# Kernel optimization log

Measured on AMD Instinct MI355X. Metric: run time of the kernel, lower is better.

Reference implementation:

```python
"""Two layers of a bidirectional hybrid encoder trunk with parallel head groups.

Each layer: pre-RMSNorm -> one combined input projection whose columns are
partitioned between (A) a Fourier token-mixing group (4 channel groups of 64)
and (B) a multi-head latent attention group (6 heads, low-rank q / kv latents,
decoupled shared rotary key, per-head QK RMSNorm, non-causal softmax over all
positions). Each group's output gets a branch RMSNorm, the two are concatenated
(256 + 768 = 1024) and mapped by one output projection into the residual.
Then pre-RMSNorm -> squared-ReLU MLP (hidden 4 * D_MODEL) -> residual.

Inputs: x (BATCH, SEQ, D_MODEL) float32, positions (BATCH, SEQ) int32,
per-layer parameters stacked on a leading DEPTH axis.
Output: (BATCH, SEQ, D_MODEL).
"""
import math
import jax, jax.numpy as jnp
from jax import lax

D_MODEL = 1024
BATCH = 16
SEQ = 2048
DEPTH = 2

F_GROUPS = 4
F_GROUP_DIM = 64
F_WIDTH = F_GROUPS * F_GROUP_DIM
N_HEADS = 6
Q_LORA = 256
KV_LORA = 256
QK_NOPE = 128
QK_ROPE = 64
V_DIM = 128
QK_DIM = QK_NOPE + QK_ROPE
A_WIDTH = N_HEADS * V_DIM
MIX_WIDTH = F_WIDTH + A_WIDTH
IN_WIDTH = F_WIDTH + Q_LORA + KV_LORA + QK_ROPE
ROPE_BASE = 10000.0
Q_BLOCK = 128
MAX_POS_OFFSET = 1024
D_FF = 4 * D_MODEL
EPS = 1e-6


def rms_norm(x, g):
    xf = x.astype(jnp.float32)
    y = xf * lax.rsqrt(jnp.mean(xf * xf, axis=-1, keepdims=True) + EPS)
    return (y * g.astype(jnp.float32)).astype(x.dtype)


def rotary_tables(positions):
    half = QK_ROPE // 2
    inv_freq = ROPE_BASE ** (-jnp.arange(half, dtype=jnp.float32) / half)
    ang = positions.astype(jnp.float32)[..., None] * inv_freq
    return jnp.cos(ang)[:, :, None, :], jnp.sin(ang)[:, :, None, :]


def apply_rotary(x, cos, sin):
    xf = x.astype(jnp.float32)
    x1, x2 = jnp.split(xf, 2, axis=-1)
    out = jnp.concatenate([x1 * cos - x2 * sin, x2 * cos + x1 * sin], axis=-1)
    return out.astype(x.dtype)


def fourier_mixer(u, w_fourier):
    b, s, _ = u.shape
    ug = u.reshape(b, s, F_GROUPS, F_GROUP_DIM).astype(jnp.float32)
    fr = jnp.real(jnp.fft.fft2(ug, axes=(1, 3), norm='ortho'))
    y = jnp.einsum('bsgc,gcd->bsgd', fr, w_fourier.astype(jnp.float32))
    return y.reshape(b, s, F_WIDTH).astype(u.dtype)


def dense_attention(q, k, v):
    b, s, h, dk = q.shape
    dv = v.shape[-1]
    nblk = s // Q_BLOCK
    scale = 1.0 / math.sqrt(dk)
    kf = jnp.transpose(k, (0, 2, 1, 3)).astype(jnp.float32)
    vf = jnp.transpose(v, (0, 2, 1, 3)).astype(jnp.float32)
    qb = jnp.transpose(q, (0, 2, 1, 3)).reshape(b, h, nblk, Q_BLOCK, dk)
    qb = jnp.transpose(qb, (2, 0, 1, 3, 4))

    def one_block(qblk):
        scores = jnp.einsum('bhqd,bhkd->bhqk', qblk.astype(jnp.float32), kf) * scale
        probs = jax.nn.softmax(scores, axis=-1)
        return jnp.einsum('bhqk,bhkd->bhqd', probs, vf)

    o = lax.map(one_block, qb)
    o = jnp.transpose(o, (1, 0, 3, 2, 4)).reshape(b, s, h, dv)
    return o.astype(q.dtype)


def mla_mixer(c_q, c_kv, k_pe, cos, sin, q_a_g, w_q_up, kv_a_g, w_kv_up, q_norm_g, k_norm_g):
    b, s, _ = c_q.shape
    q = (rms_norm(c_q, q_a_g) @ w_q_up).reshape(b, s, N_HEADS, QK_DIM)
    kv = (rms_norm(c_kv, kv_a_g) @ w_kv_up).reshape(b, s, N_HEADS, QK_NOPE + V_DIM)
    k_nope, v = kv[..., :QK_NOPE], kv[..., QK_NOPE:]
    k_pe_h = jnp.broadcast_to(k_pe[:, :, None, :], (b, s, N_HEADS, QK_ROPE))
    k = jnp.concatenate([k_nope, k_pe_h], axis=-1)
    q = rms_norm(q, q_norm_g)
    k = rms_norm(k, k_norm_g)
    q = jnp.concatenate([q[..., :QK_NOPE], apply_rotary(q[..., QK_NOPE:], cos, sin)], axis=-1)
    k = jnp.concatenate([k[..., :QK_NOPE], apply_rotary(k[..., QK_NOPE:], cos, sin)], axis=-1)
    o = dense_attention(q, k, v)
    return o.reshape(b, s, A_WIDTH)


def setup_inputs(seed: int = 0) -> dict:
    key = jax.random.key(seed)
    ks = jax.random.split(key, 18)
    f32 = jnp.float32

    def w(k, shape, fan_in):
        return jax.random.normal(k, shape, f32) * (fan_in ** -0.5)

    def gain(k, shape):
        return 1.0 + 0.05 * jax.random.normal(k, shape, f32)

    x = jax.random.normal(ks[0], (BATCH, SEQ, D_MODEL), f32)
    offsets = jax.random.randint(ks[1], (BATCH, 1), 0, MAX_POS_OFFSET, dtype=jnp.int32)
    positions = (jnp.arange(SEQ, dtype=jnp.int32)[None, :] + offsets).astype(jnp.int32)
    return {
        'x': x,
        'positions': positions,
        'attn_norm_g': gain(ks[2], (DEPTH, D_MODEL)),
        'w_in': w(ks[3], (DEPTH, D_MODEL, IN_WIDTH), D_MODEL),
        'w_fourier': w(ks[4], (DEPTH, F_GROUPS, F_GROUP_DIM, F_GROUP_DIM), F_GROUP_DIM),
        'q_a_g': gain(ks[5], (DEPTH, Q_LORA)),
        'w_q_up': w(ks[6], (DEPTH, Q_LORA, N_HEADS * QK_DIM), Q_LORA),
        'kv_a_g': gain(ks[7], (DEPTH, KV_LORA)),
        'w_kv_up': w(ks[8], (DEPTH, KV_LORA, N_HEADS * (QK_NOPE + V_DIM)), KV_LORA),
        'q_norm_g': gain(ks[9], (DEPTH, QK_DIM)),
        'k_norm_g': gain(ks[10], (DEPTH, QK_DIM)),
        'fourier_out_g': gain(ks[11], (DEPTH, F_WIDTH)),
        'attn_out_g': gain(ks[12], (DEPTH, A_WIDTH)),
        'w_out': w(ks[13], (DEPTH, MIX_WIDTH, D_MODEL), MIX_WIDTH),
        'mlp_norm_g': gain(ks[14], (DEPTH, D_MODEL)),
        'w_mlp_in': w(ks[15], (DEPTH, D_MODEL, D_FF), D_MODEL),
        'w_mlp_out': w(ks[16], (DEPTH, D_FF, D_MODEL), D_FF),
    }


def reference(x, positions, attn_norm_g, w_in, w_fourier, q_a_g, w_q_up, kv_a_g, w_kv_up,
              q_norm_g, k_norm_g, fourier_out_g, attn_out_g, w_out, mlp_norm_g,
              w_mlp_in, w_mlp_out):
    cos, sin = rotary_tables(positions)
    splits = [F_WIDTH, F_WIDTH + Q_LORA, F_WIDTH + Q_LORA + KV_LORA]
    for l in range(DEPTH):
        h = rms_norm(x, attn_norm_g[l])
        z = h @ w_in[l]
        z_f, c_q, c_kv, k_pe = jnp.split(z, splits, axis=-1)
        y_f = rms_norm(fourier_mixer(z_f, w_fourier[l]), fourier_out_g[l])
        y_a = rms_norm(mla_mixer(c_q, c_kv, k_pe, cos, sin, q_a_g[l], w_q_up[l], kv_a_g[l],
                                 w_kv_up[l], q_norm_g[l], k_norm_g[l]), attn_out_g[l])
        x = x + jnp.concatenate([y_f, y_a], axis=-1) @ w_out[l]
        hm = rms_norm(x, mlp_norm_g[l]) @ w_mlp_in[l]
        x = x + jnp.square(jax.nn.relu(hm)) @ w_mlp_out[l]
    return x
```

## Files before the change

### kernel.hip

```cpp
#include <hip/hip_runtime.h>
#include <cstdio>
#include <cstdint>

typedef unsigned short bf16_t;
typedef short bf16x8 __attribute__((ext_vector_type(8)));
typedef float f32x4 __attribute__((ext_vector_type(4)));
typedef unsigned u32x4 __attribute__((ext_vector_type(4)));
typedef unsigned u32x2 __attribute__((ext_vector_type(2)));
#define LAS __attribute__((address_space(3)))

constexpr int BATCH = 16, SEQ = 2048, DM = 1024, T = BATCH * SEQ, DEPTH = 2;
constexpr int FW = 256, QL = 256, KVL = 256, ROPE_D = 64, NOPE = 128, VD = 128, NH = 6, QKD = 192;
constexpr int INW = 832, INWP = 1024, QUPW = NH * QKD  , QUPWP = 1280, KVUPW = NH * 256  , AW = NH * VD  , FF = 4096;
constexpr float EPS = 1e-6f;
constexpr float QSCALE = 0.07216878364870322f * 1.4426950408889634f;
constexpr float DFT_NRM = 0.0027621358640099515f;

constexpr size_t MiB = 1u << 20;
constexpr size_t WS_CTL = 0;
constexpr size_t WS_W = 1 * MiB, LW = 22 * MiB;
constexpr size_t OW_IN = 0, OW_QUP = 2 * MiB, OW_KVUP = OW_QUP + 640 * 1024, OW_OUT = OW_KVUP + 768 * 1024, OW_MI = OW_OUT + 2 * MiB, OW_MO = OW_MI + 8 * MiB, OW_Y = OW_MO + 8 * MiB;
static_assert(OW_Y + 256 * 1024 <= LW, "layer weight block");
constexpr size_t WS_F = 45 * MiB;
constexpr size_t WS_SSQX = 61 * MiB;
// ... 182 lines not shown
#undef PG8_LDB
#undef PG8_MMA
#undef PG8_WAIT_V
#undef PG8_WAIT_L
#undef PG8_BAR
#undef PG8_SCHED
}
}

namespace pg8 {
__device__ __forceinline__ unsigned cvt_pk_bf16(float lo, float hi) { unsigned r; asm volatile("v_cvt_pk_bf16_f32 %0, %1, %2" : "=v"(r) : "v"(lo), "v"(hi)); return r; }
__device__ __forceinline__ u32x4 pack8(const f32x4 a, const f32x4 b) { u32x4 w; w.x = cvt_pk_bf16(a[0], a[1]); w.y = cvt_pk_bf16(a[2], a[3]); w.z = cvt_pk_bf16(b[0], b[1]); w.w = cvt_pk_bf16(b[2], b[3]); return w; }
__device__ __forceinline__ float sum4(const f32x4 a) { return (a[0] + a[1]) + (a[2] + a[3]); }
__device__ __forceinline__ float ssq4(const f32x4 a) { return (a[0] * a[0] + a[1] * a[1]) + (a[2] * a[2] + a[3] * a[3]); }
__device__ __forceinline__ float rstd16(const float* p, float invn) { const f32x4* q = (const f32x4*)p; const f32x4 a = q[0], b = q[1], c = q[2], d = q[3]; return rsqrtf(((sum4(a) + sum4(b)) + (sum4(c) + sum4(d))) * invn + 1e-6f); }
__device__ __forceinline__ float rstd4(const float* p, float invn) { const f32x4 a = *(const f32x4*)p; return rsqrtf(sum4(a) * invn + 1e-6f); }
__device__ __forceinline__ float fq_sum(float s) { return add_xor32(add_xor16(s)); }

#define PG8_EPI_BAR() do { asm volatile("s_waitcnt lgkmcnt(0)" ::: "memory"); __builtin_amdgcn_s_barrier(); asm volatile("" ::: "memory"); } while (0)
typedef float f32x2 __attribute__((ext_vector_type(2)));
typedef unsigned u32x2 __attribute__((ext_vector_type(2)));
__device__ __forceinline__ void rstd8(float (&rs)[2][4], const float* part, int row0, float invn) {
    f32x4 t[2][4];
#pragma unroll
    for (int ai = 0; ai < 2; ++ai)
#pragma unroll
        for (int m = 0; m < 4; ++m) t[ai][m] = *(const f32x4*)(part + (size_t)(row0 + ai * HALF + m * 16) * 4);
#pragma unroll
    for (int ai = 0; ai < 2; ++ai)
#pragma unroll
        for (int m = 0; m < 4; ++m) rs[ai][m] = rsqrtf(sum4(t[ai][m]) * invn + 1e-6f);
}
struct EpiMlpIn { static constexpr bool PERM = true, AFTER_DRAIN = false; static constexpr int MIDK = 0;
    unsigned char* ws;
    __device__ __forceinline__ void operator()(const f32x4 (&acc)[2][2][4][2], const Unit& u, int wr, int wc, int fr, int fq) const {
        unsigned char* wsl; { unsigned long long w_ = (unsigned long long)ws; asm volatile("" : "+s"(w_)); wsl = (unsigned char*)(__attribute__((address_space(1))) unsigned char*)w_; }
        const float* ssqx = (const float*)(wsl + WS_SSQX); bf16_t* H = (bf16_t*)(wsl + WS_H);
        const int row0 = u.pm * BM + wr * 64 + fr, col0 = u.pn * BM + wc * 32 + 8 * fq;
        float rs[2][4]; rstd8(rs, ssqx, row0, 1.f / 1024.f);
#pragma unroll
        for (int ai = 0; ai < 2; ++ai)
#pragma unroll
            for (int m = 0; m < 4; ++m) { bf16_t* rowp = H + (size_t)(row0 + ai * HALF + m * 16) * 4096 + col0;
#pragma unroll
                for (int bj = 0; bj < 2; ++bj) { f32x4 v0 = acc[ai][bj][m][0] * rs[ai][m], v1 = acc[ai][bj][m][1] * rs[ai][m];
#pragma unroll
                    for (int i = 0; i < 4; ++i) { const float a = fmaxf(v0[i], 0.f), b = fmaxf(v1[i], 0.f); v0[i] = a * a; v1[i] = b * b; }
                    *(u32x4*)(rowp + bj * HALF) = pack8(v0, v1); } }
    }
};
template <int MIDK_> struct EpiRes { static constexpr bool PERM = true, AFTER_DRAIN = false; static constexpr int MIDK = MIDK_;
    unsigned char* ws; const float* xf; float* outf; PG8_LAS float* xch;
    __device__ __forceinline__ void midk(f32x4 (&acc)[2][2][4][2], const Unit& u, int wr, int fr) const {
        unsigned char* wsl; { unsigned long long w_ = (unsigned long long)ws; asm volatile("" : "+s"(w_)); wsl = (unsigned char*)(__attribute__((address_space(1))) unsigned char*)w_; }
        const float* ssqa = (const float*)(wsl + WS_SSQA);
#pragma unroll
        for (int ai = 0; ai < 2; ++ai)
#pragma unroll
            for (int mp = 0; mp < 2; ++mp) { f32x4 a[2], b[2];
#pragma unroll
                for (int k = 0; k < 2; ++k) { const float* q = ssqa + (size_t)(u.pm * BM + ai * HALF + wr * 64 + (2 * mp + k) * 16 + fr) * 8; a[k] = *(const f32x4*)q; b[k] = *(const f32x4*)(q + 4); }
#pragma unroll
                for (int k = 0; k < 2; ++k) { const float rs = rsqrtf((sum4(a[k]) + (b[k][0] + b[k][1])) * (1.f / 768.f) + 1e-6f);
#pragma unroll
                    for (int bj = 0; bj < 2; ++bj)
#pragma unroll
                        for (int n = 0; n < 2; ++n) acc[ai][bj][2 * mp + k][n] *= rs; }
                asm volatile("" ::: "memory"); }
    }
    __device__ __forceinline__ void operator()(const f32x4 (&acc)[2][2][4][2], const Unit& u, int wr, int wc, int fr, int fq) const {
        const int row0 = u.pm * BM + wr * 64 + fr, col0 = u.pn * BM + wc * 32 + 8 * fq;
        unsigned char* wsl; { unsigned long long w_ = (unsigned long long)ws; asm volatile("" : "+s"(w_)); wsl = (unsigned char*)(__attribute__((address_space(1))) unsigned char*)w_; }
        bf16_t* XB = (bf16_t*)(wsl + WS_XB); float* ssqx = (float*)(wsl + WS_SSQX);
        PG8_LAS float* xw = xch + (wr * 64 + fr) * 4 + wc; asm volatile("" : "+v"(xw));
#pragma unroll
        for (int ai = 0; ai < 2; ++ai) { f32x4 pre[4][2][2];
            if (xf) {
#pragma unroll
                for (int m = 0; m < 4; ++m)
#pragma unroll
                    for (int bj = 0; bj < 2; ++bj) { const float* q = xf + (size_t)(row0 + ai * HALF + m * 16) * 1024 + col0 + bj * HALF; pre[m][bj][0] = *(const f32x4*)q; pre[m][bj][1] = *(const f32x4*)(q + 4); }
// ... 31 lines not shown
        unsigned char* wsl; { unsigned long long w_ = (unsigned long long)ws; asm volatile("" : "+s"(w_)); wsl = (unsigned char*)(__attribute__((address_space(1))) unsigned char*)w_; }
        const float* ssqx = (const float*)(wsl + WS_SSQX); bf16_t *UT = (bf16_t*)(wsl + WS_UT), *CQ = (bf16_t*)(wsl + WS_CQ), *CKV = (bf16_t*)(wsl + WS_CKV), *KPER = (bf16_t*)(wsl + WS_KPE);
        float *ssqcq = (float*)(wsl + WS_SSQCQ), *ssqckv = (float*)(wsl + WS_SSQCKV), *ssqpe = (float*)(wsl + WS_SSQPE); const float* rope = (const float*)(wsl + WS_ROPE);
        const int row0 = u.pm * BM + wr * 64 + fr, c0 = wc * 32 + 8 * fq, pn = u.pn;
        float rs8[2][4]; rstd8(rs8, ssqx, row0, 1.f / 1024.f);
#pragma unroll
        for (int ai = 0; ai < 2; ++ai)
#pragma unroll
            for (int m = 0; m < 4; ++m) { const int row = row0 + ai * HALF + m * 16; const float rs = rs8[ai][m];
                if (pn == 0) { const int b = row >> 11, s = row & 2047; bf16_t* base = UT + ((size_t)(b * 256 + c0)) * 2048 + s;
#pragma unroll
                    for (int bj = 0; bj < 2; ++bj)
#pragma unroll
                        for (int n = 0; n < 2; ++n)
#pragma unroll
                            for (int i = 0; i < 4; ++i) base[(size_t)(bj * HALF + 4 * n + i) * 2048] = (bf16_t)(cvt_pk_bf16(acc[ai][bj][m][n][i] * rs, 0.f) & 0xffffu);
                } else if (pn < 3) { bf16_t* dst = (pn == 1 ? CQ : CKV) + (size_t)row * 256 + c0; float s = 0.f;
#pragma unroll
                    for (int bj = 0; bj < 2; ++bj) { const f32x4 v0 = acc[ai][bj][m][0] * rs, v1 = acc[ai][bj][m][1] * rs; *(u32x4*)(dst + bj * HALF) = pack8(v0, v1); s += ssq4(v0) + ssq4(v1); }
                    s = fq_sum(s); if (fq == 0) (pn == 1 ? ssqcq : ssqckv)[(size_t)row * 4 + wc] = s;
                } else if (wc < 2) { const int j = 16 * wc + 4 * fq; const f32x4 v0 = acc[ai][0][m][0] * rs, v1 = acc[ai][0][m][1] * rs;
                    const f32x4 x1 = v0 * *(const f32x4*)(gk + 128 + j), x2 = v1 * *(const f32x4*)(gk + 160 + j);
                    const f32x4 cs = *(const f32x4*)(rope + (size_t)row * 64 + j), sn = *(const f32x4*)(rope + (size_t)row * 64 + 32 + j);
                    const f32x4 o1 = x1 * cs - x2 * sn, o2 = x2 * cs + x1 * sn;
                    *(u32x2*)(KPER + (size_t)row * 64 + j) = (u32x2){cvt_pk_bf16(o1[0], o1[1]), cvt_pk_bf16(o1[2], o1[3])};
                    *(u32x2*)(KPER + (size_t)row * 64 + 32 + j) = (u32x2){cvt_pk_bf16(o2[0], o2[1]), cvt_pk_bf16(o2[2], o2[3])};
                    float s = fq_sum(ssq4(v0) + ssq4(v1)); if (fq == 0) ssqpe[(size_t)row * 2 + wc] = s; } }
    }
};
struct EpiDft { static constexpr bool PERM = true, AFTER_DRAIN = false; static constexpr int MIDK = 0;
    unsigned char* ws;
    __device__ __forceinline__ void operator()(const f32x4 (&acc)[2][2][4][2], const Unit& u, int wr, int wc, int fr, int fq) const {
        unsigned char* wsl; { unsigned long long w_ = (unsigned long long)ws; asm volatile("" : "+s"(w_)); wsl = (unsigned char*)(__attribute__((address_space(1))) unsigned char*)w_; }
        bf16_t* PQ = (bf16_t*)(wsl + WS_PQ);
        const int pq = u.pm >> 3, sp0 = (u.pm & 7) * 256 + wr * 64 + fr, b = u.pn;
#pragma unroll
        for (int ai = 0; ai < 2; ++ai)
#pragma unroll
            for (int m = 0; m < 4; ++m) { bf16_t* rowp = PQ + ((size_t)(b * 2048 + sp0 + ai * HALF + m * 16)) * 512 + pq * 256 + wc * 32 + 8 * fq;
#pragma unroll
                for (int bj = 0; bj < 2; ++bj) *(u32x4*)(rowp + bj * HALF) = pack8(acc[ai][bj][m][0], acc[ai][bj][m][1]); }
    }
};
struct EpiQ { static constexpr bool PERM = true, AFTER_DRAIN = false; static constexpr int MIDK = 0;
    unsigned char* ws;
    __device__ __forceinline__ void operator()(const f32x4 (&acc)[2][2][4][2], const Unit& u, int wr, int wc, int fr, int fq) const {
        unsigned char* wsl; { unsigned long long w_ = (unsigned long long)ws; asm volatile("" : "+s"(w_)); wsl = (unsigned char*)(__attribute__((address_space(1))) unsigned char*)w_; }
        const float* ssqcq = (const float*)(wsl + WS_SSQCQ); bf16_t* Q = (bf16_t*)(wsl + WS_Q);
        const int row0 = u.pm * BM + wr * 64 + fr, col0 = u.pn * BM + wc * 32 + 8 * fq;
        float rs[2][4]; rstd8(rs, ssqcq, row0, 1.f / 256.f);
#pragma unroll
        for (int ai = 0; ai < 2; ++ai)
#pragma unroll
            for (int m = 0; m < 4; ++m) { bf16_t* rowp = Q + (size_t)(row0 + ai * HALF + m * 16) * 1152 + col0;
#pragma unroll
                for (int bj = 0; bj < 2; ++bj) if (col0 + bj * HALF < 1152) *(u32x4*)(rowp + bj * HALF) = pack8(acc[ai][bj][m][0] * rs[ai][m], acc[ai][bj][m][1] * rs[ai][m]); }
    }
};
struct EpiKV { static constexpr bool PERM = true, AFTER_DRAIN = false; static constexpr int MIDK = 0;
    unsigned char* ws; const float* gk; PG8_LAS float* xch;
    __device__ __forceinline__ void operator()(const f32x4 (&acc)[2][2][4][2], const Unit& u, int wr, int wc, int fr, int fq) const {
        unsigned char* wsl; { unsigned long long w_ = (unsigned long long)ws; asm volatile("" : "+s"(w_)); wsl = (unsigned char*)(__attribute__((address_space(1))) unsigned char*)w_; }
        const float *ssqckv = (const float*)(wsl + WS_SSQCKV), *ssqpe = (const float*)(wsl + WS_SSQPE); const bf16_t* KPER = (const bf16_t*)(wsl + WS_KPE); bf16_t *K = (bf16_t*)(wsl + WS_K), *V = (bf16_t*)(wsl + WS_V);
        const int h = u.pn, row0 = u.pm * BM + wr * 64 + fr, c0 = wc * 32 + 8 * fq, j4 = 4 * (4 * wc + fq);
        float rck[2][4]; rstd8(rck, ssqckv, row0, 1.f / 256.f);
        PG8_LAS float* xw = xch + (wr * 64 + fr) * 4 + wc; asm volatile("" : "+v"(xw));
        f32x2 pe2[2][4]; u32x2 kp[2][4];
#pragma unroll
        for (int ai = 0; ai < 2; ++ai)
#pragma unroll
            for (int m = 0; m < 4; ++m) { const int row = row0 + ai * HALF + m * 16; pe2[ai][m] = *(const f32x2*)(ssqpe + (size_t)row * 2); kp[ai][m] = *(const u32x2*)(KPER + (size_t)row * 64 + j4);
                const f32x4 v0 = acc[ai][0][m][0] * rck[ai][m], v1 = acc[ai][0][m][1] * rck[ai][m]; const float s = fq_sum(ssq4(v0) + ssq4(v1));
                if (fq == 0) xw[(ai * HALF + m * 16) * 4] = s; }
        const f32x4 g0 = *(const f32x4*)(gk + c0), g1 = *(const f32x4*)(gk + c0 + 4);
// ... 214 lines not shown
  LAS float* li_l = (LAS float*)(lds + OFF_WS) + wid * 64;
  LAS bf16_t* stg = (LAS bf16_t*)(lds + wid * 8192);
#pragma unroll
  for (int r = 0; r < 16; ++r) { const int orow = crow(r, hi); const float rl = __builtin_amdgcn_rcpf(li_l[orow]);
#pragma unroll
    for (int d0 = 0; d0 < 4; ++d0) stg[orow * 128 + d0 * 32 + r32] = (bf16_t)(cvtpk(o[d0][r] * rl, 0.f) & 0xffffu); }
  asm volatile("s_waitcnt lgkmcnt(0)" ::: "memory");
  { const int row = lane >> 1, half = lane & 1; const LAS u32x4* src = (const LAS u32x4*)(stg + row * 128 + half * 64); float s = 0.f;
    bf16_t* orow = Ob + (long)(wid * QBLK + row) * 1024 + half * 64;
#pragma unroll
    for (int i = 0; i < 8; ++i) { const u32x4 v = src[i]; if (VAR == 0) *(u32x4*)(orow + i * 8) = v; else asm volatile("" :: "v"(v));
#pragma unroll
      for (int e = 0; e < 4; ++e) { const float a = __builtin_bit_cast(float, v[e] << 16), b = __builtin_bit_cast(float, v[e] & 0xffff0000u); s += a * a + b * b; } }
    s = add_xor1(s);
    if (half == 0 && VAR == 0) ssq[(long)(wid * QBLK + row) * 8] = s; if (VAR != 0) asm volatile("" :: "v"(s)); }
  }
  asm volatile("s_waitcnt lgkmcnt(0)\n\ts_barrier" ::: "memory");
#undef GLDS
#undef DMA_K
#undef DMA_V
#undef WAIT_BAR
#undef RESC
#undef BAR_ONLY
#undef KEEP16
#undef NEXT3
#undef PREV3
}
#undef SBAR
}

constexpr int NWAVES = 8, MK_THREADS = NWAVES * 64;
constexpr int MK_LDS = 147456, XCH_OFF = 131072, MISC_OFF = XCH_OFF + 4096, CW_BAR = 4096, CTL_ZERO_BYTES = 65536;

__device__ __forceinline__ void tr_item(const float* W, int K, int N, int koff, const float* g1, const float* g2, int ksplit, bf16_t* WT, LAS float* scr, int item, int lane, int perm_from = 1 << 30) {
    const int nblk = N / 32, kb = item / nblk, nb = item % nblk, k0 = 64 * kb, n0 = 32 * nb;
#pragma unroll 8
    for (int i = 0; i < 32; ++i) {
        const int kk = 2 * i + (lane >> 5), kp = k0 + kk, ks = (kp + koff) & (K - 1);
        const float g = g1 ? (kp < ksplit ? g1[kp] : g2[kp - ksplit]) : 1.f;
        int nc = n0 + (lane & 31); if (nc >= perm_from) { const int c = nc - perm_from; nc = perm_from + ((c >> 2) & 1) * 32 + 16 * (c >> 5) + 4 * ((c >> 3) & 3) + (c & 3); }
        scr[kk * 33 + (lane & 31)] = W[(size_t)ks * N + nc] * g;
    }
    asm volatile("s_waitcnt lgkmcnt(0)" ::: "memory");
    const int c = lane & 7;
#pragma unroll
    for (int j = 0; j < 4; ++j) {
        const int n = (lane >> 3) + 8 * j; const LAS float* s = scr + (8 * c) * 33 + n;
        u32x4 o; o.x = pk2(s[0 * 33], s[1 * 33]); o.y = pk2(s[2 * 33], s[3 * 33]); o.z = pk2(s[4 * 33], s[5 * 33]); o.w = pk2(s[6 * 33], s[7 * 33]);
        *(u32x4*)(WT + (size_t)(n0 + n) * K + k0 + 8 * c) = o;
    }
    asm volatile("s_waitcnt lgkmcnt(0)" ::: "memory");
}

__device__ __forceinline__ void phase_prologue(const Params& p, LAS unsigned char* lds, const int tid) {
    const int lane = tid & 63, wave = tid >> 6;
    const int G = gridDim.x, gw = blockIdx.x * NWAVES + wave, NGW = G * NWAVES;
    const int gt = blockIdx.x * MK_THREADS + tid, NGT = G * MK_THREADS;
    LAS float* tab = (LAS float*)lds;
    LAS float* scr = (LAS float*)(lds + 8192 + wave * 8704);
    for (int j = tid; j < 2048; j += MK_THREADS) tab[j] = cospif((float)j * (1.0f / 1024.0f));
    __syncthreads();
    unsigned char* ws = p.ws;
    {
        constexpr int I_IN = 16 * 26, I_QU = 4 * 36, I_KV = 4 * 48, I_OUT = 16 * 32, I_MI = 16 * 128, I_MO = 64 * 32, I_L = I_IN + I_QU + I_KV + I_OUT + I_MI + I_MO;
        for (int it = gw; it < DEPTH * I_L; it += NGW) {
            const int l = it / I_L; int r = it % I_L; unsigned char* wl = ws + WS_W + (size_t)l * LW;
            if (r < I_IN) { tr_item(karg_in(I_WIN) + (size_t)l * DM * INW, DM, INW, 0, karg_in(I_ANG) + l * DM, nullptr, DM, (bf16_t*)(wl + OW_IN), scr, r, lane, 768); continue; } r -= I_IN;
            if (r < I_QU) { tr_item(karg_in(I_WQUP) + (size_t)l * QL * QUPW, QL, QUPW, 0, karg_in(I_QAG) + l * QL, nullptr, QL, (bf16_t*)(wl + OW_QUP), scr, r, lane); continue; } r -= I_QU;
            if (r < I_KV) { tr_item(karg_in(I_WKVUP) + (size_t)l * KVL * KVUPW, KVL, KVUPW, 0, karg_in(I_KVAG) + l * KVL, nullptr, KVL, (bf16_t*)(wl + OW_KVUP), scr, r, lane); continue; } r -= I_KV;
            if (r < I_OUT) { tr_item(karg_in(I_WOUT) + (size_t)l * DM * DM, DM, DM, FW, karg_in(I_AOG) + l * AW, karg_in(I_FOG) + l * FW, AW, (bf16_t*)(wl + OW_OUT), scr, r, lane); continue; } r -= I_OUT;
            if (r < I_MI) { tr_item(karg_in(I_WMI) + (size_t)l * DM * FF, DM, FF, 0, karg_in(I_MNG) + l * DM, nullptr, DM, (bf16_t*)(wl + OW_MI), scr, r, lane); continue; } r -= I_MI;
            tr_item(karg_in(I_WMO) + (size_t)l * FF * DM, FF, DM, 0, nullptr, nullptr, FF, (bf16_t*)(wl + OW_MO), scr, r, lane);
        }
    }
    {
        constexpr int C_IN = (INWP - INW) * DM / 8, C_QU = (QUPWP - QUPW) * QL / 8, C_L = C_IN + C_QU;
        for (int i = gt; i < DEPTH * C_L; i += NGT) {
            const int l = i / C_L, r = i % C_L; unsigned char* wl = ws + WS_W + (size_t)l * LW;
            u32x4* dst = (r < C_IN) ? (u32x4*)(wl + OW_IN + (size_t)INW * DM * 2) + r : (u32x4*)(wl + OW_QUP + (size_t)QUPW * QL * 2) + (r - C_IN);
            *dst = (u32x4){0u, 0u, 0u, 0u};
        }
    }
    {
        bf16_t* F = (bf16_t*)(ws + WS_F);
        for (int ci = gt; ci < 4096 * 256; ci += NGT) {
            const int r = ci >> 8, s0 = (ci & 255) * 8, pq = r >> 11, sp = r & 2047, sh = pq ? 1536 : 0;
            float v[8];
#pragma unroll
            for (int e = 0; e < 8; ++e) v[e] = tab[(sp * (s0 + e) + sh) & 2047];
            u32x4 o; o.x = pk2(v[0], v[1]); o.y = pk2(v[2], v[3]); o.z = pk2(v[4], v[5]); o.w = pk2(v[6], v[7]);
            *(u32x4*)(F + (size_t)r * 2048 + s0) = o;
        }
    }
    {
        for (int i = gt; i < DEPTH * 256 * 512; i += NGT) {
            const int l = i / (256 * 512), r = i % (256 * 512), n = r >> 9, k = r & 511, g = n >> 6, d = n & 63, pq = k >> 8, g2 = (k >> 6) & 3, c = k & 63;
            float acc = 0.f;
            if (g2 == g) {
                const float* wf = karg_in(I_WF) + ((size_t)(l * 4 + g) * 64) * 64 + d;
                const int sh = pq ? 1536 : 0;
                for (int c2 = 0; c2 < 64; ++c2) acc += tab[((((c * c2) & 63) * 32) + sh) & 2047] * wf[(size_t)c2 * 64];
                acc *= pq ? -DFT_NRM : DFT_NRM;
            }
            ((bf16_t*)(ws + WS_W + (size_t)l * LW + OW_Y))[r] = (bf16_t)f2bf(acc);
        }
    }
    {
        bf16_t* XB = (bf16_t*)(ws + WS_XB); float* SSQ = (float*)(ws + WS_SSQX);
        for (int m = gw; m < T; m += NGW) {
            const f32x4* xr = (const f32x4*)(p.x + (size_t)m * DM) + lane; f32x4 v[4]; float s = 0.f;
#pragma unroll
            for (int j = 0; j < 4; ++j) { v[j] = xr[64 * j]; s += (v[j].x * v[j].x + v[j].y * v[j].y) + (v[j].z * v[j].z + v[j].w * v[j].w); }
            s = wave_sum(s);
            u32x2* o8 = (u32x2*)(XB + (size_t)m * DM) + lane;
#pragma unroll
            for (int j = 0; j < 4; ++j) o8[64 * j] = (u32x2){pk2(v[j].x, v[j].y), pk2(v[j].z, v[j].w)};
            if (lane < 4) SSQ[(size_t)m * 4 + lane] = lane == 0 ? s : 0.f;
        }
    }
    {
        float* R = (float*)(ws + WS_ROPE);
        for (int i = gt; i < T * 32; i += NGT) {
            const int row = i >> 5, j = i & 31;
            const float inv = powf(10000.0f, -(float)j * (1.0f / 32.0f));
            const float ang = (float)p.pos[row] * inv;
            R[(size_t)row * 64 + j] = cosf(ang); R[(size_t)row * 64 + 32 + j] = sinf(ang);
        }
    }
}

#define XB_TMO      128
#define XB_XCNT(j)  (256  + 64 * (j))
#define XB_XSUB(j)  (1280 + 64 * (j))
#define XB_XGEN(j)  (2304 + 64 * (j))
#define XB_TOP      3328
#define XB_TOPGEN   3392
#define XCD_BAR_WORDS 3456
#define XB_SPIN_CAP (1u << 18)

__device__ __forceinline__ unsigned xb_ld(unsigned* p)              { return __hip_atomic_load(p, __ATOMIC_RELAXED, __HIP_MEMORY_SCOPE_AGENT); }
__device__ __forceinline__ unsigned xb_add(unsigned* p, unsigned v) { return __hip_atomic_fetch_add(p, v, __ATOMIC_RELAXED, __HIP_MEMORY_SCOPE_AGENT); }
__device__ __forceinline__ unsigned xb_xcc_id() { return (unsigned)__builtin_amdgcn_s_getreg((3 << 11) | 20) & 0xFu; }
#define XB_SPIN(cond, bar) do { unsigned _sp = 0; while (cond) { __builtin_amdgcn_s_sleep(1); \
    if ((++_sp & 255u) == 0u) { if (xb_ld(&(bar)[XB_TMO])) break; if (_sp > XB_SPIN_CAP) { atomicAdd(&(bar)[XB_TMO], 1u); break; } } } } while (0)

struct XcdBarrier {
    unsigned* bar; unsigned x;
    volatile LAS unsigned* st;
};

__device__ __forceinline__ XcdBarrier xcd_barrier_post(unsigned* bar, volatile LAS unsigned* st) {
    XcdBarrier b; b.bar = bar; b.x = xb_xcc_id(); b.st = st;
    if (threadIdx.x == 0) (void)xb_add(&bar[XB_XCNT(b.x)], 1u);
    return b;
}
__device__ __forceinline__ void xcd_barrier_complete(unsigned* bar, unsigned x, unsigned& nloc, unsigned& nx) {
    const unsigned G = gridDim.x * gridDim.y * gridDim.z;
// ... 43 lines not shown
#define DUP_PH -1
#define DUP_SUB 7
#endif
#ifndef PHM
#define PHM 0xffff
#endif
__global__ void __launch_bounds__(MK_THREADS, 2) mk(Params p) {
    extern __shared__ __attribute__((aligned(16))) unsigned char lds_raw[];
    LAS unsigned char* lds = (LAS unsigned char*)lds_raw;
    const int G = gridDim.x, bid = blockIdx.x;
#define BP(off) ((bf16_t*)(ws + (off)))
#define FP(off) ((float*)(ws + (off)))
    volatile LAS unsigned* MISC = (volatile LAS unsigned*)(lds + MISC_OFF);
    if (threadIdx.x < 32) MISC[threadIdx.x] = 0u;
    __syncthreads();
    const XcdBarrier bar = xcd_barrier_post((unsigned*)(p.ws + WS_CTL) + CW_BAR, MISC + 8);
    if (p.ph_lo == 0) {
        phase_prologue(p, lds, threadIdx.x);
        if (p.ph_hi > 1) xcd_barrier(bar);
    }
    for (int ph = p.ph_lo < 1 ? 1 : p.ph_lo; ph < p.ph_hi; ++ph) {
        for (int rep = 0; rep < ((ph == DUP_PH) ? 2 : 1); ++rep) {
            const int sub = rep == 0 ? p.sub : DUP_SUB; if (rep) __syncthreads();
        int tid = threadIdx.x; asm volatile("" : "+v"(tid));
        unsigned char* ws; { unsigned long long w_ = (unsigned long long)p.ws; asm volatile("" : "+s"(w_)); ws = (unsigned char*)(__attribute__((address_space(1))) unsigned char*)w_; }
            const int l = (ph - 1) / 6, s = (ph - 1) % 6;
            unsigned char* wl = ws + WS_W + (size_t)l * LW;
            pg8::StaticOrder S;
            if (s == 0 && ((PHM & 1) != 0)) {
                pg8::Gemm g{BP(WS_XB), (const bf16_t*)(wl + OW_IN), T, INWP, DM}; S.init(T, INWP, G, bid);
                pg8::EpiIn E{ws, karg_in(I_KNG) + l * QKD};
                pg8::gemm_phase<pg8::EpiIn, pg8::StaticOrder, true, true>(lds, g, S, E, tid);
            } else if (s == 1 && ((PHM & 2) != 0)) {
                if ((sub & 1) && ((PHM & 64) != 0)) { pg8::Gemm g{BP(WS_F), BP(WS_UT), 4096, 4096, 2048}; S.init(4096, 4096, G, bid); pg8::EpiDft E{ws};
                    pg8::gemm_phase<pg8::EpiDft, pg8::StaticOrder, true, true>(lds, g, S, E, tid); }
                if ((sub & 2) && ((PHM & 128) != 0)) { pg8::Gemm g{BP(WS_CQ), (const bf16_t*)(wl + OW_QUP), T, QUPWP, QL}; S.init(T, QUPWP, G, bid); pg8::EpiQ E{ws};
                    pg8::gemm_phase<pg8::EpiQ, pg8::StaticOrder, true, true>(lds, g, S, E, tid); }
                if ((sub & 4) && ((PHM & 512) != 0)) { pg8::Gemm g{BP(WS_CKV), (const bf16_t*)(wl + OW_KVUP), T, KVUPW, KVL}; S.init(T, KVUPW, G, bid);
                    pg8::EpiKV E{ws, karg_in(I_KNG) + l * QKD, (LAS float*)(lds + XCH_OFF)};
                    pg8::gemm_phase<pg8::EpiKV, pg8::StaticOrder, true, true>(lds, g, S, E, tid); }
            } else if (s == 2 && ((PHM & 4) != 0)) {
                if ((sub & 1) && ((PHM & 1024) != 0)) {
                    const int vcu = (G % 8 == 0) ? (bid % 8) * (G / 8) + bid / 8 : bid;
                    for (int ui = vcu; ui < BATCH * NH * 8; ui += G) { const int bh = ui >> 3, qb = ui & 7, b = bh / NH, h = bh - b * NH; const size_t row0 = (size_t)b * SEQ + qb * 256;
                        att::attn_unit<0>(BP(WS_Q) + row0 * QUPW + h * QKD, BP(WS_K) + (size_t)b * SEQ * QUPW + h * QKD, BP(WS_V) + (size_t)b * SEQ * AW + h * VD, BP(WS_MIX) + row0 * 1024 + h * VD,
                                       FP(WS_SSQA) + row0 * 8 + h, karg_in(I_QNG) + l * QKD, FP(WS_ROPE) + row0 * 64, (LAS char*)lds, tid); }
                }
                if ((sub & 2) && ((PHM & 2048) != 0)) { pg8::Gemm g{BP(WS_PQ), (const bf16_t*)(wl + OW_Y), T, 256, 512}; S.init(T, 256, G, bid);
                    pg8::EpiY E{ws, (LAS float*)(lds + XCH_OFF)};
                    pg8::gemm_phase<pg8::EpiY, pg8::StaticOrder, true, true>(lds, g, S, E, tid); }
            } else if (s == 3 && ((PHM & 8) != 0)) {
                pg8::Gemm g{BP(WS_MIX), (const bf16_t*)(wl + OW_OUT), T, DM, DM}; S.init(T, DM, G, bid);
                pg8::EpiRes<12> E{ws, l == 0 ? p.x : nullptr, nullptr, (LAS float*)(lds + XCH_OFF)};
                pg8::gemm_phase<pg8::EpiRes<12>, pg8::StaticOrder, true, true>(lds, g, S, E, tid);
            } else if (s == 4 && ((PHM & 16) != 0)) {
                pg8::Gemm g{BP(WS_XB), (const bf16_t*)(wl + OW_MI), T, FF, DM}; S.init(T, FF, G, bid);
                pg8::EpiMlpIn E{ws};
                pg8::gemm_phase<pg8::EpiMlpIn, pg8::StaticOrder, true, true>(lds, g, S, E, tid);
            } else if ((PHM & 32) != 0) {
                pg8::Gemm g{BP(WS_H), (const bf16_t*)(wl + OW_MO), T, DM, FF}; S.init(T, DM, G, bid);
                pg8::EpiRes<0> E{ws, nullptr, l == DEPTH - 1 ? p.out : nullptr, (LAS float*)(lds + XCH_OFF)};
                pg8::gemm_phase<pg8::EpiRes<0>, pg8::StaticOrder, true, true>(lds, g, S, E, tid);
            }
        }
        if (ph + 1 < p.ph_hi) xcd_barrier(bar); else __syncthreads();
    }
}


#ifdef ATTN_PROBE
__global__ void __launch_bounds__(MK_THREADS, 2) attn_probe(Params p) {
    extern __shared__ __attribute__((aligned(16))) unsigned char lds_raw[];
    LAS unsigned char* lds = (LAS unsigned char*)lds_raw;
    unsigned char* ws = p.ws; const int G = gridDim.x, bid = blockIdx.x, tid = threadIdx.x, l = 1;
    const int vcu = (G % 8 == 0) ? (bid % 8) * (G / 8) + bid / 8 : bid;
    for (int ui = vcu; ui < BATCH * NH * 8; ui += G) { const int bh = ui >> 3, qb = ui & 7, b = bh / NH, h = bh - b * NH; const size_t row0 = (size_t)b * SEQ + qb * 256;
        att::attn_unit<ATTN_PROBE>(BP(WS_Q) + row0 * QUPW + h * QKD, BP(WS_K) + (size_t)b * SEQ * QUPW + h * QKD, BP(WS_V) + (size_t)b * SEQ * AW + h * VD, BP(WS_MIX) + row0 * 1024 + h * VD,
                       FP(WS_SSQA) + row0 * 8 + h, karg_in(I_QNG) + l * QKD, FP(WS_ROPE) + row0 * 64, (LAS char*)lds, tid); }
}
#endif

extern "C" void kernel_launch(void* const* d_in, const int* in_sizes, int n_in, void* d_out, int out_size, void* d_ws, size_t ws_size, hipStream_t stream) {
    static int grid = 0;
    if (grid == 0) {
        if (n_in != 17 || in_sizes[0] != T * DM || out_size != T * DM || ws_size < WS_END) {
            fprintf(stderr, "kernel_launch: shape/workspace mismatch: n_in %d in0 %d out %d ws %zu (need %zu)\n", n_in, n_in > 0 ? in_sizes[0] : -1, out_size, ws_size, (size_t)WS_END);
            grid = -1; return; }
#ifdef ATTN_PROBE
        (void)hipFuncSetAttribute((const void*)attn_probe, hipFuncAttributeMaxDynamicSharedMemorySize, MK_LDS);
#endif
        if (hipFuncSetAttribute((const void*)mk, hipFuncAttributeMaxDynamicSharedMemorySize, MK_LDS) != hipSuccess) { fprintf(stderr, "kernel_launch: hipFuncSetAttribute failed\n"); grid = -1; return; }
        int dev = 0, cus = 0, per_cu = 0;
        if (hipGetDevice(&dev) != hipSuccess || hipDeviceGetAttribute(&cus, hipDeviceAttributeMultiprocessorCount, dev) != hipSuccess) { fprintf(stderr, "kernel_launch: device query failed\n"); grid = -1; return; }
        if (hipOccupancyMaxActiveBlocksPerMultiprocessor(&per_cu, (const void*)mk, MK_THREADS, MK_LDS) != hipSuccess || per_cu < 1) { fprintf(stderr, "kernel_launch: occupancy query says %d blocks per CU\n", per_cu); grid = -1; return; }
        grid = cus;
    }
    if (grid < 0) return;
    Params p{};
    p.x = (const float*)d_in[0]; p.pos = (const int*)d_in[1];
    for (int i = 0; i < 15; ++i) p.in[i] = (const float*)d_in[2 + i];
    p.out = (float*)d_out; p.ws = (unsigned char*)d_ws; p.ph_lo = 0; p.ph_hi = N_PHASES; p.sub = 7; p.pad = 0;
    if (hipMemsetAsync((char*)d_ws + WS_CTL, 0, CTL_ZERO_BYTES, stream) != hipSuccess) { fprintf(stderr, "kernel_launch: hipMemsetAsync failed\n"); return; }
    hipLaunchKernelGGL(mk, dim3(grid), dim3(MK_THREADS), MK_LDS, stream, p);
#ifdef ATTN_PROBE
    hipLaunchKernelGGL(attn_probe, dim3(grid), dim3(MK_THREADS), MK_LDS, stream, p);
#endif
#ifdef PHASE_PROBE
    { Params q = p; q.ph_lo = PHASE_PROBE; q.ph_hi = PHASE_PROBE + 1; q.sub = PHASE_PROBE_SUB; hipLaunchKernelGGL(mk, dim3(grid), dim3(MK_THREADS), MK_LDS, stream, q); }
#endif
    const hipError_t le = hipPeekAtLastError();
    if (le != hipSuccess) fprintf(stderr, "kernel_launch: launch failed: %s (grid %d)\n", hipGetErrorName(le), grid);
}
```

Measured before the change: 2.273 ms.

## Exploit DFT conjugate symmetry to halve DFT GEMM, speed up setup preprocessing

The sequence-axis DFT GEMM now computes only the first half of the frequency rows (2048 instead of 4096) and the epilogue writes each row plus its mirrored counterpart, negating the sine part via a sign-bit flip. The weight transpose hoists the gain loads and permutation out of the inner loop. The Fourier mixing-weight table is built per block from LDS instead of by a naive per-element loop. Rotary inverse frequencies are cached in LDS, and the Q-up GEMM start block is rotated. Debug switches are added to the MLP-in epilogue; they default off but add branches, and the mirrored writes depend on exact index handling at the row-0 and row-1024 boundaries.

```diff
diff --git a/kernel.hip b/kernel.hip
--- a/kernel.hip
+++ b/kernel.hip
@@ -238,12 +238,13 @@
         for (int m = 0; m < 4; ++m) rs[ai][m] = rsqrtf(sum4(t[ai][m]) * invn + 1e-6f);
 }
 struct EpiMlpIn { static constexpr bool PERM = true, AFTER_DRAIN = false; static constexpr int MIDK = 0;
-    unsigned char* ws;
+    unsigned char* ws; int dbg;
     __device__ __forceinline__ void operator()(const f32x4 (&acc)[2][2][4][2], const Unit& u, int wr, int wc, int fr, int fq) const {
         unsigned char* wsl; { unsigned long long w_ = (unsigned long long)ws; asm volatile("" : "+s"(w_)); wsl = (unsigned char*)(__attribute__((address_space(1))) unsigned char*)w_; }
         const float* ssqx = (const float*)(wsl + WS_SSQX); bf16_t* H = (bf16_t*)(wsl + WS_H);
         const int row0 = u.pm * BM + wr * 64 + fr, col0 = u.pn * BM + wc * 32 + 8 * fq;
-        float rs[2][4]; rstd8(rs, ssqx, row0, 1.f / 1024.f);
+        if (dbg & 4) { asm volatile("" :: "v"(acc[0][0][0][0]), "v"(acc[1][1][3][1])); return; }
+        float rs[2][4]; if (!(dbg & 2)) rstd8(rs, ssqx, row0, 1.f / 1024.f); else { for (int a_ = 0; a_ < 2; ++a_) for (int m_ = 0; m_ < 4; ++m_) rs[a_][m_] = 1.f; }
 #pragma unroll
         for (int ai = 0; ai < 2; ++ai)
 #pragma unroll
@@ -252,7 +253,7 @@
                 for (int bj = 0; bj < 2; ++bj) { f32x4 v0 = acc[ai][bj][m][0] * rs[ai][m], v1 = acc[ai][bj][m][1] * rs[ai][m];
 #pragma unroll
                     for (int i = 0; i < 4; ++i) { const float a = fmaxf(v0[i], 0.f), b = fmaxf(v1[i], 0.f); v0[i] = a * a; v1[i] = b * b; }
-                    *(u32x4*)(rowp + bj * HALF) = pack8(v0, v1); } }
+                    const u32x4 pk_ = pack8(v0, v1); if (!(dbg & 1)) *(u32x4*)(rowp + bj * HALF) = pk_; else asm volatile("" :: "v"(pk_)); } }
     }
 };
 template <int MIDK_> struct EpiRes { static constexpr bool PERM = true, AFTER_DRAIN = false; static constexpr int MIDK = MIDK_;
@@ -350,14 +351,18 @@
     unsigned char* ws;
     __device__ __forceinline__ void operator()(const f32x4 (&acc)[2][2][4][2], const Unit& u, int wr, int wc, int fr, int fq) const {
         unsigned char* wsl; { unsigned long long w_ = (unsigned long long)ws; asm volatile("" : "+s"(w_)); wsl = (unsigned char*)(__attribute__((address_space(1))) unsigned char*)w_; }
-        bf16_t* PQ = (bf16_t*)(wsl + WS_PQ);
-        const int pq = u.pm >> 3, sp0 = (u.pm & 7) * 256 + wr * 64 + fr, b = u.pn;
+        bf16_t* PQb = (bf16_t*)(wsl + WS_PQ) + (size_t)u.pn * 2048 * 512 + wc * 32 + 8 * fq;
+        const bool qpart = u.pm >= 4;
 #pragma unroll
         for (int ai = 0; ai < 2; ++ai)
 #pragma unroll
-            for (int m = 0; m < 4; ++m) { bf16_t* rowp = PQ + ((size_t)(b * 2048 + sp0 + ai * HALF + m * 16)) * 512 + pq * 256 + wc * 32 + 8 * fq;
-#pragma unroll
-                for (int bj = 0; bj < 2; ++bj) *(u32x4*)(rowp + bj * HALF) = pack8(acc[ai][bj][m][0], acc[ai][bj][m][1]); }
+            for (int m = 0; m < 4; ++m) { const int r = u.pm * BM + ai * HALF + wr * 64 + m * 16 + fr, j = qpart ? r - 1024 : r;
+#pragma unroll
+                for (int bj = 0; bj < 2; ++bj) { const u32x4 v = pack8(acc[ai][bj][m][0], acc[ai][bj][m][1]);
+                    if (!qpart) { *(u32x4*)(PQb + (size_t)j * 512 + bj * HALF) = v; if (j > 0) *(u32x4*)(PQb + (size_t)(2048 - j) * 512 + bj * HALF) = v; }
+                    else if (j == 0) { *(u32x4*)(PQb + (size_t)1024 * 512 + bj * HALF) = v;
+                        *(u32x4*)(PQb + 256 + bj * HALF) = (u32x4){0u, 0u, 0u, 0u}; *(u32x4*)(PQb + (size_t)1024 * 512 + 256 + bj * HALF) = (u32x4){0u, 0u, 0u, 0u}; }
+                    else { *(u32x4*)(PQb + (size_t)j * 512 + 256 + bj * HALF) = v; *(u32x4*)(PQb + (size_t)(2048 - j) * 512 + 256 + bj * HALF) = v ^ 0x80008000u; } } }
     }
 };
 struct EpiQ { static constexpr bool PERM = true, AFTER_DRAIN = false; static constexpr int MIDK = 0;
@@ -638,21 +643,22 @@
 constexpr int NWAVES = 8, MK_THREADS = NWAVES * 64;
 constexpr int MK_LDS = 147456, XCH_OFF = 131072, MISC_OFF = XCH_OFF + 4096, CW_BAR = 4096, CTL_ZERO_BYTES = 65536;
 
-__device__ __forceinline__ void tr_item(const float* W, int K, int N, int koff, const float* g1, const float* g2, int ksplit, bf16_t* WT, LAS float* scr, int item, int lane, int perm_from = 1 << 30) {
-    const int nblk = N / 32, kb = item / nblk, nb = item % nblk, k0 = 64 * kb, n0 = 32 * nb;
-#pragma unroll 8
+template <bool HAS_GAIN> __device__ __forceinline__ void tr_item(const float* W, int K, int N, int koff, const float* g1, const float* g2, int ksplit, bf16_t* WT, LAS float* scr, int item, int lane, int perm_from) {
+    const int nblk = N / 32, kb = item / nblk, nb = item % nblk, k0 = 64 * kb, n0 = 32 * nb, c = lane & 7;
+    f32x4 ga = (f32x4){1.f, 1.f, 1.f, 1.f}, gb = ga;
+    if (HAS_GAIN) { const int ko = k0 < ksplit ? k0 : k0 - ksplit; const float* gp = (k0 < ksplit ? g1 : g2) + ko + 8 * c; ga = *(const f32x4*)gp; gb = *(const f32x4*)(gp + 4); }
+    int nc = n0 + (lane & 31); if (nc >= perm_from) { const int cc = nc - perm_from; nc = perm_from + ((cc >> 2) & 1) * 32 + 16 * (cc >> 5) + 4 * ((cc >> 3) & 3) + (cc & 3); }
+    const float* wp = W + nc;
+#pragma unroll
     for (int i = 0; i < 32; ++i) {
-        const int kk = 2 * i + (lane >> 5), kp = k0 + kk, ks = (kp + koff) & (K - 1);
-        const float g = g1 ? (kp < ksplit ? g1[kp] : g2[kp - ksplit]) : 1.f;
-        int nc = n0 + (lane & 31); if (nc >= perm_from) { const int c = nc - perm_from; nc = perm_from + ((c >> 2) & 1) * 32 + 16 * (c >> 5) + 4 * ((c >> 3) & 3) + (c & 3); }
-        scr[kk * 33 + (lane & 31)] = W[(size_t)ks * N + nc] * g;
+        const int kk = 2 * i + (lane >> 5), ks = (k0 + kk + koff) & (K - 1);
+        scr[kk * 33 + (lane & 31)] = wp[(size_t)ks * N];
     }
     asm volatile("s_waitcnt lgkmcnt(0)" ::: "memory");
-    const int c = lane & 7;
 #pragma unroll
     for (int j = 0; j < 4; ++j) {
         const int n = (lane >> 3) + 8 * j; const LAS float* s = scr + (8 * c) * 33 + n;
-        u32x4 o; o.x = pk2(s[0 * 33], s[1 * 33]); o.y = pk2(s[2 * 33], s[3 * 33]); o.z = pk2(s[4 * 33], s[5 * 33]); o.w = pk2(s[6 * 33], s[7 * 33]);
+        u32x4 o; o.x = pk2(s[0 * 33] * ga[0], s[1 * 33] * ga[1]); o.y = pk2(s[2 * 33] * ga[2], s[3 * 33] * ga[3]); o.z = pk2(s[4 * 33] * gb[0], s[5 * 33] * gb[1]); o.w = pk2(s[6 * 33] * gb[2], s[7 * 33] * gb[3]);
         *(u32x4*)(WT + (size_t)(n0 + n) * K + k0 + 8 * c) = o;
     }
     asm volatile("s_waitcnt lgkmcnt(0)" ::: "memory");
@@ -667,19 +673,19 @@
     for (int j = tid; j < 2048; j += MK_THREADS) tab[j] = cospif((float)j * (1.0f / 1024.0f));
     __syncthreads();
     unsigned char* ws = p.ws;
-    {
+    if (p.sub & 1) {
         constexpr int I_IN = 16 * 26, I_QU = 4 * 36, I_KV = 4 * 48, I_OUT = 16 * 32, I_MI = 16 * 128, I_MO = 64 * 32, I_L = I_IN + I_QU + I_KV + I_OUT + I_MI + I_MO;
         for (int it = gw; it < DEPTH * I_L; it += NGW) {
             const int l = it / I_L; int r = it % I_L; unsigned char* wl = ws + WS_W + (size_t)l * LW;
-            if (r < I_IN) { tr_item(karg_in(I_WIN) + (size_t)l * DM * INW, DM, INW, 0, karg_in(I_ANG) + l * DM, nullptr, DM, (bf16_t*)(wl + OW_IN), scr, r, lane, 768); continue; } r -= I_IN;
-            if (r < I_QU) { tr_item(karg_in(I_WQUP) + (size_t)l * QL * QUPW, QL, QUPW, 0, karg_in(I_QAG) + l * QL, nullptr, QL, (bf16_t*)(wl + OW_QUP), scr, r, lane); continue; } r -= I_QU;
-            if (r < I_KV) { tr_item(karg_in(I_WKVUP) + (size_t)l * KVL * KVUPW, KVL, KVUPW, 0, karg_in(I_KVAG) + l * KVL, nullptr, KVL, (bf16_t*)(wl + OW_KVUP), scr, r, lane); continue; } r -= I_KV;
-            if (r < I_OUT) { tr_item(karg_in(I_WOUT) + (size_t)l * DM * DM, DM, DM, FW, karg_in(I_AOG) + l * AW, karg_in(I_FOG) + l * FW, AW, (bf16_t*)(wl + OW_OUT), scr, r, lane); continue; } r -= I_OUT;
-            if (r < I_MI) { tr_item(karg_in(I_WMI) + (size_t)l * DM * FF, DM, FF, 0, karg_in(I_MNG) + l * DM, nullptr, DM, (bf16_t*)(wl + OW_MI), scr, r, lane); continue; } r -= I_MI;
-            tr_item(karg_in(I_WMO) + (size_t)l * FF * DM, FF, DM, 0, nullptr, nullptr, FF, (bf16_t*)(wl + OW_MO), scr, r, lane);
-        }
-    }
-    {
+            if (r < I_IN) { tr_item<true>(karg_in(I_WIN) + (size_t)l * DM * INW, DM, INW, 0, karg_in(I_ANG) + l * DM, nullptr, DM, (bf16_t*)(wl + OW_IN), scr, r, lane, 768); continue; } r -= I_IN;
+            if (r < I_QU) { tr_item<true>(karg_in(I_WQUP) + (size_t)l * QL * QUPW, QL, QUPW, 0, karg_in(I_QAG) + l * QL, nullptr, QL, (bf16_t*)(wl + OW_QUP), scr, r, lane, 1 << 30); continue; } r -= I_QU;
+            if (r < I_KV) { tr_item<true>(karg_in(I_WKVUP) + (size_t)l * KVL * KVUPW, KVL, KVUPW, 0, karg_in(I_KVAG) + l * KVL, nullptr, KVL, (bf16_t*)(wl + OW_KVUP), scr, r, lane, 1 << 30); continue; } r -= I_KV;
+            if (r < I_OUT) { tr_item<true>(karg_in(I_WOUT) + (size_t)l * DM * DM, DM, DM, FW, karg_in(I_AOG) + l * AW, karg_in(I_FOG) + l * FW, AW, (bf16_t*)(wl + OW_OUT), scr, r, lane, 1 << 30); continue; } r -= I_OUT;
+            if (r < I_MI) { tr_item<true>(karg_in(I_WMI) + (size_t)l * DM * FF, DM, FF, 0, karg_in(I_MNG) + l * DM, nullptr, DM, (bf16_t*)(wl + OW_MI), scr, r, lane, 1 << 30); continue; } r -= I_MI;
+            tr_item<false>(karg_in(I_WMO) + (size_t)l * FF * DM, FF, DM, 0, nullptr, nullptr, FF, (bf16_t*)(wl + OW_MO), scr, r, lane, 1 << 30);
+        }
+    }
+    if (p.sub & 1) {
         constexpr int C_IN = (INWP - INW) * DM / 8, C_QU = (QUPWP - QUPW) * QL / 8, C_L = C_IN + C_QU;
         for (int i = gt; i < DEPTH * C_L; i += NGT) {
             const int l = i / C_L, r = i % C_L; unsigned char* wl = ws + WS_W + (size_t)l * LW;
@@ -687,10 +693,10 @@
             *dst = (u32x4){0u, 0u, 0u, 0u};
         }
     }
-    {
+    if (p.sub & 2) {
         bf16_t* F = (bf16_t*)(ws + WS_F);
-        for (int ci = gt; ci < 4096 * 256; ci += NGT) {
-            const int r = ci >> 8, s0 = (ci & 255) * 8, pq = r >> 11, sp = r & 2047, sh = pq ? 1536 : 0;
+        for (int ci = gt; ci < 2048 * 256; ci += NGT) {
+            const int r = ci >> 8, s0 = (ci & 255) * 8, sp = r > 1024 ? r - 1024 : r, sh = r > 1024 ? 1536 : 0;
             float v[8];
 #pragma unroll
             for (int e = 0; e < 8; ++e) v[e] = tab[(sp * (s0 + e) + sh) & 2047];
@@ -698,20 +704,29 @@
             *(u32x4*)(F + (size_t)r * 2048 + s0) = o;
         }
     }
-    {
-        for (int i = gt; i < DEPTH * 256 * 512; i += NGT) {
-            const int l = i / (256 * 512), r = i % (256 * 512), n = r >> 9, k = r & 511, g = n >> 6, d = n & 63, pq = k >> 8, g2 = (k >> 6) & 3, c = k & 63;
-            float acc = 0.f;
-            if (g2 == g) {
-                const float* wf = karg_in(I_WF) + ((size_t)(l * 4 + g) * 64) * 64 + d;
-                const int sh = pq ? 1536 : 0;
-                for (int c2 = 0; c2 < 64; ++c2) acc += tab[((((c * c2) & 63) * 32) + sh) & 2047] * wf[(size_t)c2 * 64];
-                acc *= pq ? -DFT_NRM : DFT_NRM;
-            }
-            ((bf16_t*)(ws + WS_W + (size_t)l * LW + OW_Y))[r] = (bf16_t)f2bf(acc);
-        }
-    }
-    {
+    if (p.sub & 4) {
+        if (blockIdx.x < DEPTH * 8) {
+            const int w = blockIdx.x, l = w >> 3, g = (w >> 1) & 3, pq = w & 1, sh = pq ? 1536 : 0;
+            LAS float* wfs = (LAS float*)(lds + 8192 + NWAVES * 8704);
+            const float* wf = karg_in(I_WF) + (size_t)(l * 4 + g) * 4096;
+            for (int i = tid; i < 4096; i += MK_THREADS) wfs[i] = wf[i];
+            __syncthreads();
+            const int d = tid & 63, cb = tid >> 6; float o[8];
+#pragma unroll
+            for (int k = 0; k < 8; ++k) o[k] = 0.f;
+            for (int c2 = 0; c2 < 64; ++c2) { const float wv = wfs[c2 * 64 + d];
+#pragma unroll
+                for (int k = 0; k < 8; ++k) o[k] += tab[((((cb * 8 + k) * c2) & 63) * 32 + sh) & 2047] * wv; }
+            const float sc = pq ? -DFT_NRM : DFT_NRM;
+            u32x4 ov; ov.x = pk2(o[0] * sc, o[1] * sc); ov.y = pk2(o[2] * sc, o[3] * sc); ov.z = pk2(o[4] * sc, o[5] * sc); ov.w = pk2(o[6] * sc, o[7] * sc);
+            *(u32x4*)((bf16_t*)(ws + WS_W + (size_t)l * LW + OW_Y) + (size_t)(g * 64 + d) * 512 + pq * 256 + g * 64 + cb * 8) = ov;
+        }
+        for (int i = gt; i < DEPTH * 256 * 64; i += NGT) {
+            const int l = i / (256 * 64), r = i % (256 * 64), n = r >> 6, k8 = r & 63, g = n >> 6, g2 = (k8 >> 3) & 3;
+            if (g2 != g) *(u32x4*)((bf16_t*)(ws + WS_W + (size_t)l * LW + OW_Y) + (size_t)n * 512 + k8 * 8) = (u32x4){0u, 0u, 0u, 0u};
+        }
+    }
+    if (p.sub & 8) {
         bf16_t* XB = (bf16_t*)(ws + WS_XB); float* SSQ = (float*)(ws + WS_SSQX);
         for (int m = gw; m < T; m += NGW) {
             const f32x4* xr = (const f32x4*)(p.x + (size_t)m * DM) + lane; f32x4 v[4]; float s = 0.f;
@@ -724,11 +739,13 @@
             if (lane < 4) SSQ[(size_t)m * 4 + lane] = lane == 0 ? s : 0.f;
         }
     }
-    {
+    if (p.sub & 16) {
         float* R = (float*)(ws + WS_ROPE);
+        LAS float* invf = (LAS float*)(lds + 8192 + NWAVES * 8704 + 16384);
+        __syncthreads(); if (tid < 32) invf[tid] = powf(10000.0f, -(float)tid * (1.0f / 32.0f)); __syncthreads();
         for (int i = gt; i < T * 32; i += NGT) {
             const int row = i >> 5, j = i & 31;
-            const float inv = powf(10000.0f, -(float)j * (1.0f / 32.0f));
+            const float inv = invf[j];
             const float ang = (float)p.pos[row] * inv;
             R[(size_t)row * 64 + j] = cosf(ang); R[(size_t)row * 64 + 32 + j] = sinf(ang);
         }
@@ -838,9 +855,9 @@
                 pg8::EpiIn E{ws, karg_in(I_KNG) + l * QKD};
                 pg8::gemm_phase<pg8::EpiIn, pg8::StaticOrder, true, true>(lds, g, S, E, tid);
             } else if (s == 1 && ((PHM & 2) != 0)) {
-                if ((sub & 1) && ((PHM & 64) != 0)) { pg8::Gemm g{BP(WS_F), BP(WS_UT), 4096, 4096, 2048}; S.init(4096, 4096, G, bid); pg8::EpiDft E{ws};
+                if ((sub & 1) && ((PHM & 64) != 0)) { pg8::Gemm g{BP(WS_F), BP(WS_UT), 2048, 4096, 2048}; S.init(2048, 4096, G, bid);     pg8::EpiDft E{ws};
                     pg8::gemm_phase<pg8::EpiDft, pg8::StaticOrder, true, true>(lds, g, S, E, tid); }
-                if ((sub & 2) && ((PHM & 128) != 0)) { pg8::Gemm g{BP(WS_CQ), (const bf16_t*)(wl + OW_QUP), T, QUPWP, QL}; S.init(T, QUPWP, G, bid); pg8::EpiQ E{ws};
+                if ((sub & 2) && ((PHM & 128) != 0)) { pg8::Gemm g{BP(WS_CQ), (const bf16_t*)(wl + OW_QUP), T, QUPWP, QL}; S.init(T, QUPWP, G, (bid + G / 2) % G);     pg8::EpiQ E{ws};
                     pg8::gemm_phase<pg8::EpiQ, pg8::StaticOrder, true, true>(lds, g, S, E, tid); }
                 if ((sub & 4) && ((PHM & 512) != 0)) { pg8::Gemm g{BP(WS_CKV), (const bf16_t*)(wl + OW_KVUP), T, KVUPW, KVL}; S.init(T, KVUPW, G, bid);
                     pg8::EpiKV E{ws, karg_in(I_KNG) + l * QKD, (LAS float*)(lds + XCH_OFF)};
@@ -861,7 +878,7 @@
                 pg8::gemm_phase<pg8::EpiRes<12>, pg8::StaticOrder, true, true>(lds, g, S, E, tid);
             } else if (s == 4 && ((PHM & 16) != 0)) {
                 pg8::Gemm g{BP(WS_XB), (const bf16_t*)(wl + OW_MI), T, FF, DM}; S.init(T, FF, G, bid);
-                pg8::EpiMlpIn E{ws};
+                pg8::EpiMlpIn E{ws, p.pad};
                 pg8::gemm_phase<pg8::EpiMlpIn, pg8::StaticOrder, true, true>(lds, g, S, E, tid);
             } else if ((PHM & 32) != 0) {
                 pg8::Gemm g{BP(WS_H), (const bf16_t*)(wl + OW_MO), T, DM, FF}; S.init(T, DM, G, bid);
@@ -905,14 +922,17 @@
     Params p{};
     p.x = (const float*)d_in[0]; p.pos = (const int*)d_in[1];
     for (int i = 0; i < 15; ++i) p.in[i] = (const float*)d_in[2 + i];
-    p.out = (float*)d_out; p.ws = (unsigned char*)d_ws; p.ph_lo = 0; p.ph_hi = N_PHASES; p.sub = 7; p.pad = 0;
+    p.out = (float*)d_out; p.ws = (unsigned char*)d_ws; p.ph_lo = 0; p.ph_hi = N_PHASES; p.sub = 31; p.pad = 0;
     if (hipMemsetAsync((char*)d_ws + WS_CTL, 0, CTL_ZERO_BYTES, stream) != hipSuccess) { fprintf(stderr, "kernel_launch: hipMemsetAsync failed\n"); return; }
     hipLaunchKernelGGL(mk, dim3(grid), dim3(MK_THREADS), MK_LDS, stream, p);
 #ifdef ATTN_PROBE
     hipLaunchKernelGGL(attn_probe, dim3(grid), dim3(MK_THREADS), MK_LDS, stream, p);
 #endif
+#ifndef PHASE_PROBE_DBG
+#define PHASE_PROBE_DBG 0
+#endif
 #ifdef PHASE_PROBE
-    { Params q = p; q.ph_lo = PHASE_PROBE; q.ph_hi = PHASE_PROBE + 1; q.sub = PHASE_PROBE_SUB; hipLaunchKernelGGL(mk, dim3(grid), dim3(MK_THREADS), MK_LDS, stream, q); }
+    { Params q = p; q.ph_lo = PHASE_PROBE; q.ph_hi = PHASE_PROBE + 1; q.sub = PHASE_PROBE_SUB; q.pad = PHASE_PROBE_DBG; hipLaunchKernelGGL(mk, dim3(grid), dim3(MK_THREADS), MK_LDS, stream, q); }
 #endif
     const hipError_t le = hipPeekAtLastError();
     if (le != hipSuccess) fprintf(stderr, "kernel_launch: launch failed: %s (grid %d)\n", hipGetErrorName(le), grid);
```

Result: faster. 2.214 ms (-2.6%).
